# Optimization experiments

Hardware: AMD Instinct MI355X
Metric: run time of the kernel (lower is better)

The kernel has to match this reference:

```python
import jax, jax.numpy as jnp
from jax import lax
import numpy as np

D_MODEL = 1024
BATCH = 4
SEQ = 4096
DEPTH = 1
DEC_BATCH = 32
DEC_SEQ = 32
PAST_LEN = 2048

CHUNK = 64
GDN_HEADS = 4
GDN_DK = 128
GDN_DV = 128
GDN_CONV = 4
ATT_HEADS = 8
ATT_DH = 64
BAND_CHUNKS = 8
WINDOW = BAND_CHUNKS * CHUNK
MAX_REL = 128
D_FF = 2816
FFN_CONV = 3
EPS = 1e-6

GDN_QKV = GDN_HEADS * (2 * GDN_DK + GDN_DV)
GDN_Z = GDN_HEADS * GDN_DV
ATT_W = ATT_HEADS * ATT_DH
MIX_WIDTH = GDN_HEADS * GDN_DV + ATT_W
IN_COLS = GDN_QKV + GDN_Z + 2 * GDN_HEADS + 3 * ATT_W


def rmsnorm(x, w):
    xf = x.astype(jnp.float32)
    y = xf * lax.rsqrt(jnp.mean(xf * xf, axis=-1, keepdims=True) + EPS)
    return (y * w.astype(jnp.float32)).astype(x.dtype)


def l2norm(x):
    xf = x.astype(jnp.float32)
    return xf * lax.rsqrt(jnp.sum(xf * xf, axis=-1, keepdims=True) + EPS)


def causal_dwconv(x, prev, w):
    width = w.shape[0]
    t = x.shape[1]
    xp = jnp.concatenate([prev.astype(x.dtype), x], axis=1)
    out = sum(xp[:, i:i + t] * w[i].astype(x.dtype) for i in range(width))
    return out, xp[:, xp.shape[1] - (width - 1):]


def gated_delta_chunked(q, k, v, g, beta, s0, chunk):
    B, T, H, DK = q.shape
    DV = v.shape[-1]
    N = T // chunk
    f32 = jnp.float32

    def blocks(a):
        a = a.astype(f32).reshape((B, N, chunk) + a.shape[2:])
        return jnp.moveaxis(a, (1, 3), (0, 2))

    q = blocks(q) * (DK ** -0.5)
    k = blocks(k)
    v = blocks(v)
    g = blocks(g)
    beta = blocks(beta)
    G = jnp.cumsum(g, axis=-1)
    incl = jnp.tril(jnp.ones((chunk, chunk), bool))
    strict = jnp.tril(jnp.ones((chunk, chunk), bool), k=-1)
    diff = G[..., :, None] - G[..., None, :]
    gam = jnp.where(incl, jnp.exp(jnp.where(incl, diff, 0.0)), 0.0)
    kb = k * beta[..., None]
    a_mat = jnp.where(strict, jnp.einsum('nbhid,nbhjd->nbhij', kb, k) * gam, 0.0)
    eye = jnp.eye(chunk, dtype=f32)
    rhs = jnp.concatenate([v * beta[..., None], kb * jnp.exp(G)[..., None]], axis=-1)
    sol = lax.linalg.triangular_solve(eye + a_mat, rhs, left_side=True, lower=True, unit_diagonal=True)
    u_blk, w_blk = sol[..., :DV], sol[..., DV:]
    qk = jnp.where(incl, jnp.einsum('nbhid,nbhjd->nbhij', q, k) * gam, 0.0)
    qg = q * jnp.exp(G)[..., None]
    kg = k * jnp.exp(G[..., -1:] - G)[..., None]
    decay_last = jnp.exp(G[..., -1])

    def step(S, xs):
        qg_c, kg_c, u_c, w_c, qk_c, dl = xs
        v_new = u_c - jnp.einsum('bhck,bhkv->bhcv', w_c, S)
        o = jnp.einsum('bhck,bhkv->bhcv', qg_c, S) + jnp.einsum('bhij,bhjv->bhiv', qk_c, v_new)
        S = S * dl[..., None, None] + jnp.einsum('bhck,bhcv->bhkv', kg_c, v_new)
        return S, o

    S, o = lax.scan(step, s0.astype(f32), (qg, kg, u_blk, w_blk, qk, decay_last))
    o = jnp.moveaxis(o, (0, 2), (1, 3)).reshape(B, T, H, DV)
    return o, S


def gated_deltanet(qkv, z, b_raw, a_raw, conv_prev, s0, conv_w, a_log, dt_bias, norm_w, chunk):
    B, T, _ = qkv.shape
    qkv, conv_state = causal_dwconv(qkv, conv_prev, conv_w)
    qkv = jax.nn.silu(qkv)
    q, k, v = jnp.split(qkv, [GDN_HEADS * GDN_DK, 2 * GDN_HEADS * GDN_DK], axis=-1)
    q = l2norm(q.reshape(B, T, GDN_HEADS, GDN_DK))
    k = l2norm(k.reshape(B, T, GDN_HEADS, GDN_DK))
    v = v.reshape(B, T, GDN_HEADS, GDN_DV)
    beta = jax.nn.sigmoid(b_raw.astype(jnp.float32))
    g = -jnp.exp(a_log.astype(jnp.float32)) * jax.nn.softplus(a_raw.astype(jnp.float32) + dt_bias.astype(jnp.float32))
    o, S = gated_delta_chunked(q, k, v, g, beta, s0, chunk)
    o = rmsnorm(o.astype(qkv.dtype), norm_w) * jax.nn.silu(z.reshape(B, T, GDN_HEADS, GDN_DV))
    return o.reshape(B, T, GDN_Z), S.astype(s0.dtype), conv_state


def rel_bias_lookup(table, rel):
    idx = jnp.clip(rel, -MAX_REL, MAX_REL) + MAX_REL
    return table[:, idx].astype(jnp.float32)


def band_attention_prompt(q, k, v, table):
    B, T, H, DH = q.shape
    N = T // CHUNK
    nb = BAND_CHUNKS + 1
    qc = q.reshape(B, N, CHUNK, H, DH)
    pad = jnp.zeros((B, WINDOW, H, DH), k.dtype)
    kc = jnp.concatenate([pad, k], axis=1).reshape(B, N + BAND_CHUNKS, CHUNK, H, DH)
    vc = jnp.concatenate([pad, v], axis=1).reshape(B, N + BAND_CHUNKS, CHUNK, H, DH)
    kband = jnp.concatenate([kc[:, m:m + N] for m in range(nb)], axis=2)
    vband = jnp.concatenate([vc[:, m:m + N] for m in range(nb)], axis=2)
    s = jnp.einsum('bnqhd,bnkhd->bnhqk', qc, kband).astype(jnp.float32) * (DH ** -0.5)
    rel = WINDOW + jnp.arange(CHUNK)[:, None] - jnp.arange(nb * CHUNK)[None, :]
    s = s + rel_bias_lookup(table, rel)[None, None]
    key_pos = (jnp.arange(N)[:, None] - BAND_CHUNKS) * CHUNK + jnp.arange(nb * CHUNK)[None, :]
    s = jnp.where((key_pos >= 0)[None, :, None, None, :], s, -jnp.inf)
    p = jax.nn.softmax(s, axis=-1).astype(v.dtype)
    o = jnp.einsum('bnhqk,bnkhd->bnqhd', p, vband)
    return o.reshape(B, T, H, DH)


def band_attention_sample(q, k_new, v_new, k_cache, v_cache, table):
    T = q.shape[1]
    lc = k_cache.shape[1]
    kk = jnp.concatenate([k_cache.astype(k_new.dtype), k_new], axis=1)
    vv = jnp.concatenate([v_cache.astype(v_new.dtype), v_new], axis=1)
    s = jnp.einsum('bqhd,bkhd->bhqk', q, kk).astype(jnp.float32) * (ATT_DH ** -0.5)
    rel = lc + jnp.arange(T)[:, None] - jnp.arange(lc + T)[None, :]
    s = s + rel_bias_lookup(table, rel)[None]
    p = jax.nn.softmax(s, axis=-1).astype(vv.dtype)
    return jnp.einsum('bhqk,bkhd->bqhd', p, vv)


def hybrid_layer(x, band_cache, s0, qkv_prev, ffn_prev, gdn_chunk, lw):
    (norm_mix_pre, w_in, qkv_conv_w, a_log, dt_bias, gdn_norm_w, rel_bias,
     attn_norm_w, w_out, norm_mix_post, norm_ffn_pre, w_gate_up, ffn_conv_w,
     ffn_conv_b, w_down, norm_ffn_post) = lw
    B, T, _ = x.shape
    u = rmsnorm(x, norm_mix_pre)
    p = u @ w_in
    c0 = GDN_QKV
    c1 = c0 + GDN_Z
    c2 = c1 + GDN_HEADS
    c3 = c2 + GDN_HEADS
    c4 = c3 + ATT_W
    c5 = c4 + ATT_W
    qkv_a, z_a, b_a, a_a, q_b, k_b, v_b = jnp.split(p, [c0, c1, c2, c3, c4, c5], axis=-1)
    o_a, s_new, qkv_state = gated_deltanet(qkv_a, z_a, b_a, a_a, qkv_prev, s0, qkv_conv_w,
                                           a_log, dt_bias, gdn_norm_w, gdn_chunk)
    q_b = q_b.reshape(B, T, ATT_HEADS, ATT_DH)
    k_b = k_b.reshape(B, T, ATT_HEADS, ATT_DH)
    v_b = v_b.reshape(B, T, ATT_HEADS, ATT_DH)
    if band_cache is None:
        o_b = band_attention_prompt(q_b, k_b, v_b, rel_bias)
        keep = min(WINDOW, T)
        k_rows, v_rows = k_b[:, T - keep:], v_b[:, T - keep:]
    else:
        o_b = band_attention_sample(q_b, k_b, v_b, band_cache[0], band_cache[1], rel_bias)
        k_rows, v_rows = k_b, v_b
    o_b = rmsnorm(o_b, attn_norm_w).reshape(B, T, ATT_W)
    mix = jnp.concatenate([o_a, o_b], axis=-1) @ w_out
    x = x + rmsnorm(mix, norm_mix_post)
    u = rmsnorm(x, norm_ffn_pre)
    gate, up = jnp.split(u @ w_gate_up, 2, axis=-1)
    gate, ffn_state = causal_dwconv(gate, ffn_prev, ffn_conv_w)
    h = jax.nn.gelu(gate + ffn_conv_b.astype(gate.dtype), approximate=True) * up
    x = x + rmsnorm(h @ w_down, norm_ffn_post)
    return x, k_rows, v_rows, s_new, qkv_state, ffn_state


def setup_inputs(seed: int = 0) -> dict:
    key = jax.random.key(seed)
    ks = jax.random.split(key, 32)
    f32 = jnp.float32
    lc = min(WINDOW, PAST_LEN)

    def nrm(k, shape, scale):
        return jax.random.normal(k, shape, f32) * scale

    def gain(k, n):
        return 1.0 + 0.01 * jax.random.normal(k, (DEPTH, n), f32)

    dt = jnp.exp(jax.random.uniform(ks[9], (DEPTH, GDN_HEADS), f32, np.log(0.001), np.log(0.1)))
    return {
        'x_prompt': nrm(ks[0], (BATCH, SEQ, D_MODEL), 1.0),
        'x_sample': nrm(ks[1], (DEC_BATCH, DEC_SEQ, D_MODEL), 1.0),
        'cache_band_k': nrm(ks[2], (DEPTH, DEC_BATCH, lc, ATT_HEADS, ATT_DH), 1.0),
        'cache_band_v': nrm(ks[3], (DEPTH, DEC_BATCH, lc, ATT_HEADS, ATT_DH), 1.0),
        'state_delta': nrm(ks[4], (DEPTH, DEC_BATCH, GDN_HEADS, GDN_DK, GDN_DV), 0.1),
        'state_qkv_conv': nrm(ks[5], (DEPTH, DEC_BATCH, GDN_CONV - 1, GDN_QKV), 1.0),
        'state_ffn_conv': nrm(ks[6], (DEPTH, DEC_BATCH, FFN_CONV - 1, D_FF), 1.0),
        'norm_mix_pre': gain(ks[7], D_MODEL),
        'w_in': nrm(ks[8], (DEPTH, D_MODEL, IN_COLS), D_MODEL ** -0.5),
        'qkv_conv_w': nrm(ks[10], (DEPTH, GDN_CONV, GDN_QKV), GDN_CONV ** -0.5),
        'a_log': jnp.log(jax.random.uniform(ks[11], (DEPTH, GDN_HEADS), f32, 1.0, 16.0)),
        'dt_bias': dt + jnp.log(-jnp.expm1(-dt)),
        'gdn_norm_w': gain(ks[12], GDN_DV),
        'rel_bias': nrm(ks[13], (DEPTH, ATT_HEADS, 2 * MAX_REL + 1), 0.1),
        'attn_norm_w': gain(ks[14], ATT_DH),
        'w_out': nrm(ks[15], (DEPTH, MIX_WIDTH, D_MODEL), MIX_WIDTH ** -0.5),
        'norm_mix_post': gain(ks[16], D_MODEL),
        'norm_ffn_pre': gain(ks[17], D_MODEL),
        'w_gate_up': nrm(ks[18], (DEPTH, D_MODEL, 2 * D_FF), D_MODEL ** -0.5),
        'ffn_conv_w': nrm(ks[19], (DEPTH, FFN_CONV, D_FF), FFN_CONV ** -0.5),
        'ffn_conv_b': nrm(ks[20], (DEPTH, D_FF), 0.01),
        'w_down': nrm(ks[21], (DEPTH, D_FF, D_MODEL), D_FF ** -0.5),
        'norm_ffn_post': gain(ks[22], D_MODEL),
    }


def _stack(outs, i):
    return jnp.stack([o[i] for o in outs], axis=0)


def reference(x_prompt, x_sample, cache_band_k, cache_band_v, state_delta, state_qkv_conv,
              state_ffn_conv, norm_mix_pre, w_in, qkv_conv_w, a_log, dt_bias, gdn_norm_w,
              rel_bias, attn_norm_w, w_out, norm_mix_post, norm_ffn_pre, w_gate_up,
              ffn_conv_w, ffn_conv_b, w_down, norm_ffn_post):
    weights = (norm_mix_pre, w_in, qkv_conv_w, a_log, dt_bias, gdn_norm_w, rel_bias,
               attn_norm_w, w_out, norm_mix_post, norm_ffn_pre, w_gate_up, ffn_conv_w,
               ffn_conv_b, w_down, norm_ffn_post)
    xp, xs = x_prompt, x_sample
    bp = xp.shape[0]
    outs_p, outs_s = [], []
    for l in range(DEPTH):
        lw = tuple(w[l] for w in weights)
        s0_p = jnp.zeros((bp, GDN_HEADS, GDN_DK, GDN_DV), xp.dtype)
        qkv0_p = jnp.zeros((bp, GDN_CONV - 1, GDN_QKV), xp.dtype)
        ffn0_p = jnp.zeros((bp, FFN_CONV - 1, D_FF), xp.dtype)
        xp, kp, vp, sp, cqp, cfp = hybrid_layer(xp, None, s0_p, qkv0_p, ffn0_p, CHUNK, lw)
        xs, ksm, vsm, ssm, cqs, cfs = hybrid_layer(
            xs, (cache_band_k[l], cache_band_v[l]), state_delta[l], state_qkv_conv[l],
            state_ffn_conv[l], xs.shape[1], lw)
        outs_p.append((kp, vp, sp, cqp, cfp))
        outs_s.append((ksm, vsm, ssm, cqs, cfs))
# ... rest of the reference not shown
```

## Files before the change

kernel.hip:

```cpp
#include <hip/hip_runtime.h>
#include <cstdio>
#include <cstdint>
namespace pg8 {
#define PG8_LAS __attribute__((address_space(3)))
typedef unsigned short bf16_t;
typedef short bf16x8 __attribute__((ext_vector_type(8)));
typedef float f32x4 __attribute__((ext_vector_type(4)));
typedef unsigned u32x4 __attribute__((ext_vector_type(4)));
constexpr int BM = 256, BK = 64, HALF = 128, HTB = HALF * BK * 2  , STAGE_BYTES = 8 * HTB, NXCD = 8, WGM = 8;

__host__ __device__ __forceinline__ int lds_byte(int r, int c) { const int st = (r >> 4) * 2 + (c >> 5), rr = r & 15, cc = c & 31, ob = rr * 64 + cc * 2; return st * 1024 + (ob ^ (((ob >> 9) & 1) << 5)); }
__host__ __device__ __forceinline__ void stage_rc(int b, int& R, int& C) { const int st = b / 1024, sb = b % 1024, swz = sb ^ (((sb >> 9) & 1) << 5); R = (st >> 1) * 16 + swz / 64; C = (st & 1) * 32 + (swz % 64) / 2; }
__host__ __device__ __forceinline__ int perm32(int rho) { const int n = rho >> 4, i = rho & 15; return 8 * (i >> 2) + 4 * n + (i & 3); }

struct Unit { int pm, pn, kq; };
struct Gemm { const bf16_t* A; const bf16_t* Bt; int M, N, K, ld; };

struct StaticOrder {
    int nM, nN, nwg, G, c;
    __host__ __device__ void init(int M, int N, int G_, int c_) { nM = M / BM; nN = N / BM; nwg = nM * nN; G = G_; c = c_; }
    __host__ __device__ bool next(int i, Unit& u) const {
        const long L = (long)i * G + c; if (L >= nwg) return false;
        int wgid = (int)L; { const int q = nwg / NXCD, r = nwg % NXCD, xcd = wgid % NXCD, off = wgid / NXCD; wgid = (xcd < r ? xcd * (q + 1) : r * (q + 1) + (xcd - r) * q) + off; }
        const int nig = WGM * nN, gid = wgid / nig, fm = gid * WGM, gsz = (nM - fm) < WGM ? (nM - fm) : WGM;
// ... 31 lines not shown
        float sc = 1.f; if (split_cols) { const int t = colt / split_cols; base += (size_t)t * split_stride; colt -= t * split_cols; if (t == 0) sc = scale0; }
        const int col0 = colt + wc * 32 + 8 * fq, bcol0 = u.pn * BM + wc * 32 + 8 * fq;
        f32x4 bv[2][2];
#pragma unroll
        for (int bj = 0; bj < 2; ++bj)
#pragma unroll
            for (int n = 0; n < 2; ++n) bv[bj][n] = bias ? *(const f32x4*)(bias + bcol0 + bj * HALF + 4 * n) : (f32x4){0.f, 0.f, 0.f, 0.f};
#pragma unroll
        for (int ai = 0; ai < 2; ++ai)
#pragma unroll
            for (int m = 0; m < 4; ++m) { bf16_t* rowp = base + (size_t)(row0 + ai * HALF + m * 16) * ldc + col0;
#pragma unroll
                for (int bj = 0; bj < 2; ++bj) { f32x4 v0 = acc[ai][bj][m][0] + bv[bj][0], v1 = acc[ai][bj][m][1] + bv[bj][1];
                    if (ACT == 1) { f32x2 a = gelu_pk((f32x2){v0[0], v0[1]}), b = gelu_pk((f32x2){v0[2], v0[3]}), c = gelu_pk((f32x2){v1[0], v1[1]}), d = gelu_pk((f32x2){v1[2], v1[3]});
                        v0 = (f32x4){a.x, a.y, b.x, b.y}; v1 = (f32x4){c.x, c.y, d.x, d.y}; }
                    v0 = v0 * sc; v1 = v1 * sc; u32x4 w; w.x = cvt_pk_bf16(v0[0], v0[1]); w.y = cvt_pk_bf16(v0[2], v0[3]); w.z = cvt_pk_bf16(v1[0], v1[1]); w.w = cvt_pk_bf16(v1[2], v1[3]);
                    *(u32x4*)(rowp + bj * HALF) = w; } }
    }
};

struct EpiF32 {
    static constexpr bool PERM = false, AFTER_DRAIN = false;
    float* O; int ldc; size_t kq_stride;
    __device__ __forceinline__ void operator()(const f32x4 (&acc)[2][2][4][2], const Unit& u, int wr, int wc, int fr, int fq) const {
        const int row0 = u.pm * BM + wr * 64 + fr, col0 = u.pn * BM + wc * 32 + 4 * fq;
#pragma unroll
        for (int ai = 0; ai < 2; ++ai)
#pragma unroll
            for (int m = 0; m < 4; ++m) { float* rowp = O + (size_t)u.kq * kq_stride + (size_t)(row0 + ai * HALF + m * 16) * ldc + col0;
#pragma unroll
                for (int bj = 0; bj < 2; ++bj)
#pragma unroll
                    for (int n = 0; n < 2; ++n) *(f32x4*)(rowp + bj * HALF + n * 16) = acc[ai][bj][m][n]; }
    }
};

template <class Epi, class Sched, bool ALIGN_EPI = false, bool SP2 = false>
__device__ __forceinline__ void gemm_phase(PG8_LAS unsigned char* lds, const Gemm g, const Sched& S, const Epi& E) {
    const int tid = threadIdx.x, wid = __builtin_amdgcn_readfirstlane(tid >> 6), lane = tid & 63, wr = wid >> 2, wc = wid & 3, fr = lane & 15, fq = lane >> 4;
    const int K = g.K, ld = g.ld, nt = K / BK;
    unsigned voffA[2], voffB[2];
#pragma unroll
    for (int i = 0; i < 2; ++i) { int R, C; stage_rc(tid * 16 + i * 8192, R, C); const int Rb = Epi::PERM ? ((R & ~31) + perm32(R & 31)) : R;
        voffA[i] = (unsigned)(R * ld + C) * 2u; voffB[i] = (unsigned)(Rb * ld + C) * 2u; }
    const size_t kstep = (size_t)(BK * 2);
    const size_t hstep = (size_t)HALF * ld * 2;
    const size_t tstep = 2 * hstep;
    const unsigned ldsw = (unsigned)wid * 1024u;
    const int aoff = lds_byte(wr * 64 + fr, fq * 8), boff = lds_byte(wc * 32 + fr, fq * 8);
#define PG8_SA(b, h) (((b) * 2 + (h)) * HTB)
#define PG8_SB(b, h) ((4 + (b) * 2 + (h)) * HTB)
#define PG8_STAGE(bufoff, gbase, voff) do { _Pragma("unroll") for (int _i = 0; _i < 2; ++_i) \
        __builtin_amdgcn_global_load_lds((const unsigned*)((const char*)(gbase) + (voff)[_i]), (PG8_LAS unsigned*)(lds + (bufoff) + ldsw + _i * 8192), 16, 0, 0); } while (0)
#define PG8_LDA(dst, b, h) do { _Pragma("unroll") for (int m = 0; m < 4; ++m) _Pragma("unroll") for (int k = 0; k < 2; ++k) dst[m][k] = *(const PG8_LAS bf16x8*)(lds + PG8_SA(b, h) + aoff + m * 2048 + k * 1024); } while (0)
#define PG8_LDB(dst, b, h) do { _Pragma("unroll") for (int n = 0; n < 2; ++n) _Pragma("unroll") for (int k = 0; k < 2; ++k) dst[n][k] = *(const PG8_LAS bf16x8*)(lds + PG8_SB(b, h) + boff + n * 2048 + k * 1024); } while (0)
#define PG8_MMA(ai, bj, At, Bt) do { __builtin_amdgcn_s_setprio(1); _Pragma("unroll") for (int m = 0; m < 4; ++m) _Pragma("unroll") for (int n = 0; n < 2; ++n) _Pragma("unroll") for (int k = 0; k < 2; ++k) \
        acc[ai][bj][m][n] = __builtin_amdgcn_mfma_f32_16x16x32_bf16(Bt[n][k], At[m][k], acc[ai][bj][m][n], 0, 0, 0); __builtin_amdgcn_s_setprio(0); } while (0)
#define PG8_WAIT_V(n) asm volatile("s_waitcnt vmcnt(" #n ")" ::: "memory")
#define PG8_WAIT_L(n) asm volatile("s_waitcnt lgkmcnt(" #n ")" ::: "memory")
#define PG8_BAR __builtin_amdgcn_s_barrier()
#define PG8_SCHED __builtin_amdgcn_sched_barrier(0)
    Unit cur, nxt; int ui = 0;
    if (!S.next(0, cur)) return;
    f32x4 acc[2][2][4][2];
#pragma unroll
    for (int a = 0; a < 2; ++a)
// ... 211 lines not shown

__device__ __forceinline__ void p0_transpose_item(const float* W, int ldw, int K, int N, bf16* WT, int row_off, LAS float* scr, int item, int lane) {
    const int nblk = N / 32, kb = item / nblk, nb = item % nblk, k0 = 64 * kb, n0 = 32 * nb;
#pragma unroll 8
    for (int i = 0; i < 32; ++i) { const int kk = 2 * i + (lane >> 5); scr[kk * 33 + (lane & 31)] = W[(size_t)(k0 + kk) * ldw + n0 + (lane & 31)]; }
    LDS_WAIT(); asm volatile("" ::: "memory");
    const int c = lane & 7;
#pragma unroll
    for (int j = 0; j < 4; ++j) { const int n = (lane >> 3) + 8 * j; const LAS float* s = scr + (8 * c) * 33 + n;
        v4u o; o.x = pk2(s[0 * 33], s[1 * 33]); o.y = pk2(s[2 * 33], s[3 * 33]); o.z = pk2(s[4 * 33], s[5 * 33]); o.w = pk2(s[6 * 33], s[7 * 33]);
        *(v4u*)(WT + (size_t)(row_off + n0 + n) * K + k0 + 8 * c) = o; }
    LDS_WAIT(); asm volatile("" ::: "memory");
}

__device__ __forceinline__ void phase_prologue(LAS unsigned char* lds, const float* xp, const float* xs, const float* nw, const float* w_in, const float* w_out, const float* w_gu, const float* w_dn,
                                               unsigned char* ws, int vcu, int G, int tid, int lane, int wave) {
    LAS float* scr = (LAS float*)(lds + wave * 8448);
    LAS float* W8T = (LAS float*)(lds + 67584);
    for (int k = tid; k < 1024; k += 512) {
        const f32x4 a = *(const f32x4*)(w_in + (size_t)k * INC + 2048), b = *(const f32x4*)(w_in + (size_t)k * INC + 2052);
        W8T[0 * 1024 + k] = a.x; W8T[1 * 1024 + k] = a.y; W8T[2 * 1024 + k] = a.z; W8T[3 * 1024 + k] = a.w;
        W8T[4 * 1024 + k] = b.x; W8T[5 * 1024 + k] = b.y; W8T[6 * 1024 + k] = b.z; W8T[7 * 1024 + k] = b.w;
    }
    __syncthreads();
    const int gw = vcu * NWAVES + wave, NGW = G * NWAVES;
    bf16* Win_t = (bf16*)(ws + WS_WIN); bf16* Wout_t = (bf16*)(ws + WS_WOUT); bf16* Wgu_t = (bf16*)(ws + WS_WGU); bf16* Wdn_t = (bf16*)(ws + WS_WDN);
    constexpr int I_A = 16 * 64, I_B = 16 * 48, I_O = 16 * 32, I_GU = 16 * 176, I_DN = 44 * 32;
    constexpr int NITEMS = I_A + I_B + I_O + I_GU + I_DN;
    for (int it = gw; it < NITEMS; it += NGW) {
        int r = it;
        if (r < I_A) { p0_transpose_item(w_in, INC, D, 2048, Win_t, 0, scr, r, lane); continue; } r -= I_A;
        if (r < I_B) { p0_transpose_item(w_in + 2056, INC, D, 1536, Win_t, 2048, scr, r, lane); continue; } r -= I_B;
        if (r < I_O) { p0_transpose_item(w_out, D, D, D, Wout_t, 0, scr, r, lane); continue; } r -= I_O;
        if (r < I_GU) { p0_transpose_item(w_gu, 2 * FF, D, 2 * FF, Wgu_t, 0, scr, r, lane); continue; } r -= I_GU;
        p0_transpose_item(w_dn, D, FF, D, Wdn_t, 0, scr, r, lane);
    }
    bf16* U = (bf16*)(ws + WS_U); float* AB = (float*)(ws + WS_AB);
    for (int m = gw; m < M; m += NGW) {
        const float* xrow = m < MP ? xp + (size_t)m * D : xs + (size_t)(m - MP) * D;
        f32x4 v[4]; float s = 0.f;
#pragma unroll
        for (int j = 0; j < 4; ++j) { v[j] = ((const f32x4*)xrow)[lane + 64 * j]; s += (v[j].x * v[j].x + v[j].y * v[j].y) + (v[j].z * v[j].z + v[j].w * v[j].w); }
        const float rstd = rsq_(wave_sum(s) * (1.f / D) + EPS);
        unsigned long long* o8 = (unsigned long long*)(U + (size_t)m * D) + lane;
#pragma unroll
        for (int j = 0; j < 4; ++j) { const f32x4 g = ((const f32x4*)nw)[lane + 64 * j]; v[j] = v[j] * rstd * g;
            o8[64 * j] = (unsigned long long)pk2(v[j].x, v[j].y) | ((unsigned long long)pk2(v[j].z, v[j].w) << 32); }
        float dv = 0.f;
#pragma unroll
        for (int jj = 0; jj < 8; ++jj) { float acc = 0.f;
#pragma unroll
            for (int j = 0; j < 4; ++j) { const f32x4 w = *(const LAS f32x4*)(W8T + jj * 1024 + 4 * lane + 256 * j); acc += (v[j].x * w.x + v[j].y * w.y) + (v[j].z * w.z + v[j].w * w.w); }
            acc = wave_sum(acc); if (lane == jj) dv = acc; }
        if (lane < 8) AB[(size_t)m * 8 + lane] = dv;
    }
}

__device__ __forceinline__ void phase_copy_outputs(const bf16* P, float* out, int gtid, int nth) {
    for (int e = gtid; e < 4 * 512 * 512; e += nth) { const int b = e >> 18, j = (e >> 9) & 511, c = e & 511; const size_t row = (size_t)(b * SEQ + 3584 + j) * NIN;
        out[O_BKP + e] = bf1(P[row + PC_KB + c]); out[O_BVP + e] = bf1(P[row + PC_VB + c]); }
    for (int e = gtid; e < 32 * 32 * 512; e += nth) { const int r = e >> 9, c = e & 511; const size_t row = (size_t)(MP + r) * NIN;
        out[O_BKS + e] = bf1(P[row + PC_KB + c]); out[O_BVS + e] = bf1(P[row + PC_VB + c]); }
    for (int e = gtid; e < 4 * 3 * 1536; e += nth) { const int b = e / 4608, i = (e / 1536) % 3, c = e % 1536; out[O_QCP + e] = bf1(P[(size_t)(b * SEQ + 4093 + i) * NIN + c]); }
    for (int e = gtid; e < 32 * 3 * 1536; e += nth) { const int b = e / 4608, i = (e / 1536) % 3, c = e % 1536; out[O_QCS + e] = bf1(P[(size_t)(MP + b * 32 + 29 + i) * NIN + c]); }
}

__device__ __forceinline__ bf16x8 pack8(const f32x4& a, const f32x4& b) { const v4u t = {pk2(a[0], a[1]), pk2(a[2], a[3]), pk2(b[0], b[1]), pk2(b[2], b[3])}; return __builtin_bit_cast(bf16x8, t); }
// ... 389 lines not shown
    }
}
__device__ __forceinline__ void phase_rows1(const float* xp, const float* xs, const bf16* mixb, const float* slab, int ns, const float* w_post, const float* w_pre2, float* out, bf16* U, int gw, int NGW, int lane) {
    for (int m = gw; m < M; m += NGW) {
        const float* xrow = m < MP ? xp + (size_t)m * D : xs + (size_t)(m - MP) * D;
        f32x4 v[4], xv[4]; float s = 0.f;
        load_gemm_row(v, mixb, slab, ns, m, lane);
#pragma unroll
        for (int j = 0; j < 4; ++j) { xv[j] = ((const f32x4*)xrow)[lane + 64 * j]; s += (v[j].x * v[j].x + v[j].y * v[j].y) + (v[j].z * v[j].z + v[j].w * v[j].w); }
        const float rstd = rsq_(wave_sum(s) * (1.f / D) + EPS); float s2 = 0.f;
#pragma unroll
        for (int j = 0; j < 4; ++j) { const f32x4 g = ((const f32x4*)w_post)[lane + 64 * j]; v[j] = xv[j] + v[j] * rstd * g; ((f32x4*)(out + (size_t)m * D))[lane + 64 * j] = v[j];
            s2 += (v[j].x * v[j].x + v[j].y * v[j].y) + (v[j].z * v[j].z + v[j].w * v[j].w); }
        const float rstd2 = rsq_(wave_sum(s2) * (1.f / D) + EPS);
        unsigned long long* o8 = (unsigned long long*)(U + (size_t)m * D) + lane;
#pragma unroll
        for (int j = 0; j < 4; ++j) { const f32x4 g = ((const f32x4*)w_pre2)[lane + 64 * j]; const f32x4 t = v[j] * rstd2 * g;
            o8[64 * j] = (unsigned long long)pk2(t.x, t.y) | ((unsigned long long)pk2(t.z, t.w) << 32); }
    }
}
__device__ __forceinline__ void phase_rows2(const bf16* dnb, const float* slab, int ns, const float* w, float* out, int gw, int NGW, int lane) {
    for (int m = gw; m < M; m += NGW) {
        f32x4 v[4]; float s = 0.f;
        load_gemm_row(v, dnb, slab, ns, m, lane);
#pragma unroll
        for (int j = 0; j < 4; ++j) s += (v[j].x * v[j].x + v[j].y * v[j].y) + (v[j].z * v[j].z + v[j].w * v[j].w);
        const float rstd = rsq_(wave_sum(s) * (1.f / D) + EPS);
#pragma unroll
        for (int j = 0; j < 4; ++j) { const f32x4 g = ((const f32x4*)w)[lane + 64 * j]; f32x4* op = (f32x4*)(out + (size_t)m * D) + lane + 64 * j; *op = *op + v[j] * rstd * g; }
    }
}
__device__ __forceinline__ float gelu_tanh(float x) { const float y = 0.7978845608028654f * (x + 0.044715f * x * x * x); const float t = 1.f - 2.f * __builtin_amdgcn_rcpf(1.f + __builtin_amdgcn_exp2f(2.8853900817779268f * y)); return 0.5f * x * (1.f + t); }
__device__ __forceinline__ void unpack8(const v4u t, float (&g)[8]) { g[0] = bflo(t.x); g[1] = bfhi(t.x); g[2] = bflo(t.y); g[3] = bfhi(t.y); g[4] = bflo(t.z); g[5] = bfhi(t.z); g[6] = bflo(t.w); g[7] = bfhi(t.w); }
__device__ __forceinline__ void phase_h(const bf16* Gt, bf16* UP, const float* st_ffn, const float* cw, const float* cb, float* out, int gtid, int nth) {
    constexpr int CG = FF / 8, RB = 16, NRB = M / RB;
    for (int task = gtid; task < NRB * CG; task += nth) {
        const int rb = task / CG, c = (task % CG) * 8; const int m0 = rb * RB;
        const bool smp = m0 >= MP; const int tl = smp ? 32 : SEQ;
        int tpos = smp ? ((m0 - MP) & 31) : (m0 & (SEQ - 1)); const int bsm = smp ? ((m0 - MP) >> 5) : (m0 >> 12);
        float w0[8], w1[8], w2[8], bb[8];
        { const f32x4 a = *(const f32x4*)(cw + c), b2 = *(const f32x4*)(cw + c + 4); w0[0] = a.x; w0[1] = a.y; w0[2] = a.z; w0[3] = a.w; w0[4] = b2.x; w0[5] = b2.y; w0[6] = b2.z; w0[7] = b2.w; }
        { const f32x4 a = *(const f32x4*)(cw + FF + c), b2 = *(const f32x4*)(cw + FF + c + 4); w1[0] = a.x; w1[1] = a.y; w1[2] = a.z; w1[3] = a.w; w1[4] = b2.x; w1[5] = b2.y; w1[6] = b2.z; w1[7] = b2.w; }
        { const f32x4 a = *(const f32x4*)(cw + 2 * FF + c), b2 = *(const f32x4*)(cw + 2 * FF + c + 4); w2[0] = a.x; w2[1] = a.y; w2[2] = a.z; w2[3] = a.w; w2[4] = b2.x; w2[5] = b2.y; w2[6] = b2.z; w2[7] = b2.w; }
        { const f32x4 a = *(const f32x4*)(cb + c), b2 = *(const f32x4*)(cb + c + 4); bb[0] = a.x; bb[1] = a.y; bb[2] = a.z; bb[3] = a.w; bb[4] = b2.x; bb[5] = b2.y; bb[6] = b2.z; bb[7] = b2.w; }
        float g0[8], g1[8];
        if (tpos >= 2) { unpack8(*(const v4u*)(Gt + (size_t)(m0 - 2) * FF + c), g0); unpack8(*(const v4u*)(Gt + (size_t)(m0 - 1) * FF + c), g1); }
        else if (smp) {
#pragma unroll
            for (int e = 0; e < 8; ++e) { g0[e] = st_ffn[((size_t)bsm * 2 + 0) * FF + c + e]; g1[e] = st_ffn[((size_t)bsm * 2 + 1) * FF + c + e]; } }
        else {
#pragma unroll
            for (int e = 0; e < 8; ++e) { g0[e] = 0.f; g1[e] = 0.f; } }
#pragma unroll 8
        for (int i = 0; i < RB; ++i) {
            const int m = m0 + i;
            float g2[8], up[8], hv[8];
            unpack8(*(const v4u*)(Gt + (size_t)m * FF + c), g2); unpack8(*(const v4u*)(UP + (size_t)m * FF + c), up);
#pragma unroll
            for (int e = 0; e < 8; ++e) { const float x = w0[e] * g0[e] + w1[e] * g1[e] + w2[e] * g2[e] + bb[e]; hv[e] = gelu_tanh(x) * up[e]; }
            *(v4u*)(UP + (size_t)m * FF + c) = (v4u){pk2(hv[0], hv[1]), pk2(hv[2], hv[3]), pk2(hv[4], hv[5]), pk2(hv[6], hv[7])};
            if (tpos + i >= tl - 2) { const int k = tpos + i - (tl - 2); float* op = (smp ? out + O_FCS : out + O_FCP) + ((size_t)bsm * 2 + k) * FF + c;
#pragma unroll
                for (int e = 0; e < 8; ++e) op[e] = g2[e]; }
#pragma unroll
            for (int e = 0; e < 8; ++e) { g0[e] = g1[e]; g1[e] = g2[e]; }
        }
    }
}

#ifndef MK_N_LAUNCHES
#define MK_N_LAUNCHES 1
#endif
constexpr int NPH = 11;
constexpr int N_LAUNCHES = MK_N_LAUNCHES;
struct Args { const float* in[23]; float* out; unsigned char* ws; int ph_lo, ph_hi, li, pad; };
__global__ void __launch_bounds__(NWAVES * 64, 2) hybrid_fwd(Args args) {
    extern __shared__ __attribute__((aligned(16))) unsigned char lds_raw[];
    LAS unsigned char* lds = (LAS unsigned char*)lds_raw;
    volatile LAS unsigned* MISC = (volatile LAS unsigned*)(lds + MISC_OFF);
    const int tid = threadIdx.x, lane = tid & 63, wave = __builtin_amdgcn_readfirstlane(tid >> 6);
    const int G = gridDim.x; const int bx = blockIdx.x; const int vcu = (G % 8 == 0) ? (bx % 8) * (G / 8) + bx / 8 : bx;
    unsigned char* ws = args.ws; float* out = args.out;
    gu32* ctl = (gu32*)(ws + WS_CTL);
#define x_prompt (args.in[0])
#define x_sample (args.in[1])
#define cache_k (args.in[2])
#define cache_v (args.in[3])
#define state_delta (args.in[4])
#define state_qkv (args.in[5])
#define state_ffn (args.in[6])
#define norm_mix_pre (args.in[7])
#define w_in (args.in[8])
#define qkv_conv_w (args.in[9])
#define a_log (args.in[10])
#define dt_bias (args.in[11])
#define gdn_norm_w (args.in[12])
#define rel_bias (args.in[13])
#define attn_norm_w (args.in[14])
#define w_out (args.in[15])
#define norm_mix_post (args.in[16])
#define norm_ffn_pre (args.in[17])
#define w_gate_up (args.in[18])
#define ffn_conv_w (args.in[19])
#define ffn_conv_b (args.in[20])
#define w_down (args.in[21])
#define norm_ffn_post (args.in[22])
#define Win_t ((bf16*)(ws + WS_WIN))
#define Wout_t ((bf16*)(ws + WS_WOUT))
#define Wgu_t ((bf16*)(ws + WS_WGU))
#define Wdn_t ((bf16*)(ws + WS_WDN))
#define AB ((float*)(ws + WS_AB))
#define DL ((float*)(ws + WS_DL))
#define U ((bf16*)(ws + WS_U))
#define GQK ((bf16*)(ws + WS_GQK))
#define GS ((bf16*)(ws + WS_GS))
#define P ((bf16*)(ws + WS_P))
#define MIXIN ((bf16*)(ws + WS_MIXIN))
#define MIXB ((bf16*)(ws + WS_P))
#define SLAB1 ((float*)(ws + WS_P + 34 * MiB))
#define DOWNB ((bf16*)(ws + WS_U))
#define SLAB2 ((float*)(ws + WS_G))
#define Gt ((bf16*)(ws + WS_G))
#define UP ((bf16*)(ws + WS_UP))
#define GMAIN ((bf16*)out)

    for (int u = tid; u < 64; u += NWAVES * 64) ((LAS unsigned*)(lds + MISC_OFF))[u] = 0u;
    __syncthreads();
    XcdBarrier bar; bar.bar = (unsigned*)(ctl + CW_BAR); bar.x = 0; bar.st = nullptr;
    if (N_LAUNCHES == 1) bar = xcd_barrier_post((unsigned*)(ctl + CW_BAR), MISC + 8);
#define GRID_BAR() do { if (N_LAUNCHES == 1) xcd_barrier(bar); } while (0)
    const int lo = args.ph_lo, hi_ = args.ph_hi;
#define IN(k) (lo <= (k) && (k) < hi_)
#define BOTH(k) (IN(k) && IN((k) + 1))
    const int gw = vcu * NWAVES + wave, NGW = G * NWAVES, gtid = bx * (NWAVES * 64) + tid, nth = G * NWAVES * 64;

    if (IN(0)) { phase_prologue(lds, x_prompt, x_sample, norm_mix_pre, w_in, w_out, w_gate_up, w_down, ws, vcu, G, tid, lane, wave); if (BOTH(0)) GRID_BAR(); }

    if (IN(1)) {
        pg8::Gemm g{U, Win_t, M, NIN, D, D}; pg8::StaticOrder S; S.init(M, NIN, G, bx);
        pg8::EpiBf16<0> E{P, NIN, nullptr, 0, 0, 1.f};
        pg8::gemm_phase<pg8::EpiBf16<0>, pg8::StaticOrder, true, true>(lds, g, S, E);
        if (BOTH(1)) GRID_BAR();
    }

    if (IN(2)) {
        phase_copy_outputs(P, out, gtid, nth);
        for (int u = bx; u < 1152; u += G) gdn_pre_unit(lds, u, P, AB, state_qkv, qkv_conv_w, a_log, dt_bias, GMAIN, GQK, GS, DL, tid, lane, wave);
        if (BOTH(2)) GRID_BAR();
    }

    if (IN(3)) {
        if (bx < 32) {
            const int sidx = bx & 15, half = bx >> 4; const int b = sidx >> 2, h = sidx & 3; const int u0 = b * 256 + h * 64; const size_t m0 = (size_t)b * SEQ;
            scan_half(lds, half, 64, 64, GMAIN + (size_t)u0 * 32768, 32768, GQK + (size_t)u0 * 4096, 4096, DL + u0, nullptr, out + O_DP + (size_t)(b * 4 + h) * 16384,
                      MIXIN + m0 * D + h * 128, (unsigned)(((size_t)M * D - (m0 * D + h * 128)) * 2), half == 0 ? ctl + 1024 + 64 * sidx : (gu32*)nullptr, tid, lane, wave);
        } else if (bx >= G - 16) {
            const int sidx = bx - (G - 16); const int b = sidx >> 2, h = sidx & 3; const int u0 = b * 256 + h * 64;
            scan_helper(ctl + 1024 + 64 * sidx, GMAIN + (size_t)u0 * 32768, 32768, GQK + (size_t)u0 * 4096, 4096, (float*)(ws + WS_DL + 65536), tid, lane);
        } else {
            for (int hu = bx - 32; hu < 256; hu += (G - 48)) {
                const int su = hu >> 1, half = hu & 1; const int b = su >> 2, h = su & 3; const size_t m0 = (size_t)MP + b * 32; const bf16* base = GS + (size_t)su * 36864;
                scan_half(lds, half, 1, 32, base, 0, base + 32768, 0, DL + 1024 + su, state_delta + (size_t)su * 16384, out + O_DS + (size_t)su * 16384,
                          MIXIN + m0 * D + h * 128, (unsigned)(((size_t)M * D - (m0 * D + h * 128)) * 2), (gu32*)nullptr, tid, lane, wave);
            }
            LAS unsigned char* wl = lds + wave * ATT_WAVE_LDS;
            int bt_h = -1;
            for (int it = (bx - 32) * NWAVES + wave; it < 4352; it += (G - 48) * NWAVES) attn_item(wl, it, bt_h, P, cache_k, cache_v, rel_bias, attn_norm_w, MIXIN, lane);
        }
        if (BOTH(3)) GRID_BAR();
    }

    if (IN(4)) { phase_gdn_finish(P, MIXIN, gdn_norm_w, gw, NGW, lane); if (BOTH(4)) GRID_BAR(); }

    if (IN(5)) {
        { pg8::Gemm g{MIXIN, Wout_t, MP, D, D, D}; pg8::StaticOrder S; S.init(MP, D, G, bx);
          pg8::EpiBf16<0> E{MIXB, D, nullptr, 0, 0, 1.f};
          pg8::gemm_phase<pg8::EpiBf16<0>, pg8::StaticOrder, true, true>(lds, g, S, E); }
        { pg8::Gemm g{MIXIN, Wout_t, M, D, 256, D}; pg8::SplitOrder S; S.init(MP / 256, MS / 256, D / 256, 4, bx);
          pg8::EpiF32 E{SLAB1 - (size_t)MP * D, D, (size_t)MS * D};
          pg8::gemm_phase<pg8::EpiF32, pg8::SplitOrder, true, true>(lds, g, S, E); }
        if (BOTH(5)) GRID_BAR();
    }

    if (IN(6)) { phase_rows1(x_prompt, x_sample, MIXB, SLAB1, 4, norm_mix_post, norm_ffn_pre, out, U, gw, NGW, lane); if (BOTH(6)) GRID_BAR(); }

    if (IN(7)) {
        pg8::Gemm g{U, Wgu_t, M, 2 * FF, D, D}; pg8::StaticOrder S; S.init(M, 2 * FF, G, bx);
        pg8::EpiBf16<0> E{Gt, FF, nullptr, FF, (size_t)M * FF, 1.f};
        pg8::gemm_phase<pg8::EpiBf16<0>, pg8::StaticOrder, true, true>(lds, g, S, E);
        if (BOTH(7)) GRID_BAR();
    }

    if (IN(8)) { phase_h(Gt, UP, state_ffn, ffn_conv_w, ffn_conv_b, out, gtid, nth); if (BOTH(8)) GRID_BAR(); }

    if (IN(9)) {
        { pg8::Gemm g{UP, Wdn_t, MP, D, FF, FF}; pg8::StaticOrder S; S.init(MP, D, G, bx);
          pg8::EpiBf16<0> E{DOWNB, D, nullptr, 0, 0, 1.f};
          pg8::gemm_phase<pg8::EpiBf16<0>, pg8::StaticOrder, true, true>(lds, g, S, E); }
        { pg8::Gemm g{UP, Wdn_t, M, D, 256, FF}; pg8::SplitOrder S; S.init(MP / 256, MS / 256, D / 256, 11, bx);
          pg8::EpiF32 E{SLAB2 - (size_t)MP * D, D, (size_t)MS * D};
          pg8::gemm_phase<pg8::EpiF32, pg8::SplitOrder, true, true>(lds, g, S, E); }
        if (BOTH(9)) GRID_BAR();
    }

    if (IN(10)) phase_rows2(DOWNB, SLAB2, 11, norm_ffn_post, out, gw, NGW, lane);
#undef IN
#undef BOTH
#undef GRID_BAR
}

extern "C" void kernel_launch(void* const* d_in, const int* in_sizes, int n_in, void* d_out, int out_size, void* d_ws, size_t ws_size, hipStream_t stream) {
    static int grid = 0;
    if (grid == 0) {
        if (n_in != 23 || out_size != 23699456 || ws_size < WS_END) { fprintf(stderr, "kernel_launch: unexpected shapes (n_in %d, out %d, ws %zu); nothing launched\n", n_in, out_size, ws_size); grid = -1; return; }
        int dev = 0, cus = 0, per_cu = 0;
        if (hipGetDevice(&dev) != hipSuccess || hipDeviceGetAttribute(&cus, hipDeviceAttributeMultiprocessorCount, dev) != hipSuccess) { grid = -1; return; }
        if (hipFuncSetAttribute((const void*)hybrid_fwd, hipFuncAttributeMaxDynamicSharedMemorySize, LDS_BYTES) != hipSuccess) { fprintf(stderr, "kernel_launch: hipFuncSetAttribute failed\n"); grid = -1; return; }
        if (hipOccupancyMaxActiveBlocksPerMultiprocessor(&per_cu, (const void*)hybrid_fwd, NWAVES * 64, LDS_BYTES) != hipSuccess || per_cu < 1) fprintf(stderr, "kernel_launch: occupancy query reports %d\n", per_cu);
        (void)hipGetLastError();
        grid = cus;
    }
    if (grid < 0) return;
    if (hipMemsetAsync((char*)d_ws + WS_CTL, 0, CTL_ZERO_BYTES, stream) != hipSuccess) { fprintf(stderr, "kernel_launch: memset failed\n"); return; }
    Args a{};
    for (int i = 0; i < 23; ++i) a.in[i] = (const float*)d_in[i];
    a.out = (float*)d_out; a.ws = (unsigned char*)d_ws;
// ... 10 lines not shown
```

Measured before the change: 915.9 us.

## Fuse FFN causal conv and GELU gating into gate/up GEMM epilogue

The gate/up projection epilogue now computes the width-3 causal depthwise conv, GELU and the up-multiply directly from accumulators. It uses DPP row rotations to get neighbouring rows and LDS to exchange tile-boundary rows between waves. The gate/up weight transpose is interleaved into 128-column blocks so each output tile holds matching gate and up columns. Only rows at 256-row tile boundaries are recomputed in a small fixup phase from a side buffer, which removes the full gate/up round trip through memory. The cost is a heavier epilogue with an extra barrier and intricate boundary handling that risks correctness.

```diff
diff --git a/kernel.hip b/kernel.hip
--- a/kernel.hip
+++ b/kernel.hip
@@ -87,6 +87,71 @@
                 for (int bj = 0; bj < 2; ++bj)
 #pragma unroll
                     for (int n = 0; n < 2; ++n) *(f32x4*)(rowp + bj * HALF + n * 16) = acc[ai][bj][m][n]; }
+    }
+};
+__device__ __forceinline__ float dpp_ror(float v, int ctrl_is_2) { return ctrl_is_2 ? __uint_as_float((unsigned)__builtin_amdgcn_update_dpp(0, (int)__float_as_uint(v), 0x122, 0xF, 0xF, false))
+                                                                               : __uint_as_float((unsigned)__builtin_amdgcn_update_dpp(0, (int)__float_as_uint(v), 0x121, 0xF, 0xF, false)); }
+__device__ __forceinline__ float gelu_tanh_f(float x) { const float y = 0.7978845608028654f * (x + 0.044715f * x * x * x); const float t = 1.f - 2.f * __builtin_amdgcn_rcpf(1.f + __builtin_amdgcn_exp2f(2.8853900817779268f * y)); return 0.5f * x * (1.f + t); }
+typedef PG8_LAS float PG8_LAS_F;
+struct EpiGlu {
+    static constexpr bool PERM = true, AFTER_DRAIN = false;
+    bf16_t* H; int ff; const float* cw; const float* cb; bf16_t* SB; float* fcp; float* fcs; int mp; PG8_LAS_F* XB;
+    __device__ __forceinline__ void operator()(const f32x4 (&acc)[2][2][4][2], const Unit& u, int wr, int wc, int fr, int fq) const {
+        const int hl = wc * 32 + 8 * fq, hc = 128 * u.pn + hl;
+        float w0[8], w1[8], w2[8], bb[8];
+#pragma unroll
+        for (int n = 0; n < 2; ++n) { const f32x4 a = *(const f32x4*)(cw + hc + 4 * n), b = *(const f32x4*)(cw + ff + hc + 4 * n), c = *(const f32x4*)(cw + 2 * ff + hc + 4 * n), d = *(const f32x4*)(cb + hc + 4 * n);
+#pragma unroll
+            for (int e = 0; e < 4; ++e) { w0[4 * n + e] = a[e]; w1[4 * n + e] = b[e]; w2[4 * n + e] = c[e]; bb[4 * n + e] = d[e]; } }
+        if (fr >= 14) {
+#pragma unroll
+            for (int ai = 0; ai < 2; ++ai)
+#pragma unroll
+                for (int n = 0; n < 2; ++n) *(PG8_LAS f32x4*)(XB + (((ai * 2 + wr) * 2 + (fr - 14)) * 128 + hl + 4 * n)) = acc[ai][0][3][n];
+        }
+        asm volatile("s_waitcnt lgkmcnt(0)\n\ts_barrier" ::: "memory");
+#pragma unroll
+        for (int ai = 0; ai < 2; ++ai) {
+            float pm1[8], pm2[8];
+            if (wr == 1 || ai == 1) { const PG8_LAS float* src = XB + ((wr == 1 ? ai * 2 + 0 : 0 * 2 + 1) * 2) * 128 + hl;
+#pragma unroll
+                for (int n = 0; n < 2; ++n) { const f32x4 a = *(const PG8_LAS f32x4*)(src + 4 * n), b = *(const PG8_LAS f32x4*)(src + 128 + 4 * n);
+#pragma unroll
+                    for (int e = 0; e < 4; ++e) { pm2[4 * n + e] = a[e]; pm1[4 * n + e] = b[e]; } } }
+            else {
+#pragma unroll
+                for (int c = 0; c < 8; ++c) { pm1[c] = 0.f; pm2[c] = 0.f; } }
+            float q1[8], q2[8];
+#pragma unroll
+            for (int m = 0; m < 4; ++m) {
+                const int row = u.pm * BM + ai * HALF + wr * 64 + m * 16 + fr;
+                float hv[8];
+#pragma unroll
+                for (int c = 0; c < 8; ++c) {
+                    const float g = acc[ai][0][m][c >> 2][c & 3], up = acc[ai][1][m][c >> 2][c & 3];
+                    const float r1 = dpp_ror(g, 0), r2 = dpp_ror(g, 1);
+                    const float g1 = (fr >= 1) ? r1 : (m > 0 ? q1[c] : pm1[c]);
+                    const float g0 = (fr >= 2) ? r2 : (m > 0 ? q2[c] : (fr == 1 ? pm1[c] : pm2[c]));
+                    q1[c] = r1; q2[c] = r2;
+                    hv[c] = gelu_tanh_f(w0[c] * g0 + w1[c] * g1 + w2[c] * g + bb[c]) * up;
+                }
+                u32x4 w; w.x = cvt_pk_bf16(hv[0], hv[1]); w.y = cvt_pk_bf16(hv[2], hv[3]); w.z = cvt_pk_bf16(hv[4], hv[5]); w.w = cvt_pk_bf16(hv[6], hv[7]);
+                *(u32x4*)(H + (size_t)row * ff + hc) = w;
+                const bool t01 = ((m & 1) == 0) && fr < 2, t3031 = ((m & 1) == 1) && fr >= 14;
+                if (t01 || t3031) {
+                    const int slot = t01 ? fr : fr - 12; bf16_t* sp = SB + (((size_t)(row >> 5) * 4 + slot) * 2) * ff + hc;
+                    u32x4 gw; gw.x = cvt_pk_bf16(acc[ai][0][m][0][0], acc[ai][0][m][0][1]); gw.y = cvt_pk_bf16(acc[ai][0][m][0][2], acc[ai][0][m][0][3]); gw.z = cvt_pk_bf16(acc[ai][0][m][1][0], acc[ai][0][m][1][1]); gw.w = cvt_pk_bf16(acc[ai][0][m][1][2], acc[ai][0][m][1][3]);
+                    u32x4 uw; uw.x = cvt_pk_bf16(acc[ai][1][m][0][0], acc[ai][1][m][0][1]); uw.y = cvt_pk_bf16(acc[ai][1][m][0][2], acc[ai][1][m][0][3]); uw.z = cvt_pk_bf16(acc[ai][1][m][1][0], acc[ai][1][m][1][1]); uw.w = cvt_pk_bf16(acc[ai][1][m][1][2], acc[ai][1][m][1][3]);
+                    *(u32x4*)sp = gw; *(u32x4*)(sp + ff) = uw;
+                    if (t3031) {
+                        float* op = nullptr;
+                        if (row >= mp) op = fcs + ((size_t)((row - mp) >> 5) * 2 + (fr - 14)) * ff + hc;
+                        else if ((row & 4095) >= 4094) op = fcp + ((size_t)(row >> 12) * 2 + (fr - 14)) * ff + hc;
+                        if (op) { *(f32x4*)op = acc[ai][0][m][0]; *(f32x4*)(op + 4) = acc[ai][0][m][1]; }
+                    }
+                }
+            }
+        }
     }
 };
 
@@ -364,7 +429,10 @@
         if (r < I_A) { p0_transpose_item(w_in, INC, D, 2048, Win_t, 0, scr, r, lane); continue; } r -= I_A;
         if (r < I_B) { p0_transpose_item(w_in + 2056, INC, D, 1536, Win_t, 2048, scr, r, lane); continue; } r -= I_B;
         if (r < I_O) { p0_transpose_item(w_out, D, D, D, Wout_t, 0, scr, r, lane); continue; } r -= I_O;
-        if (r < I_GU) { p0_transpose_item(w_gu, 2 * FF, D, 2 * FF, Wgu_t, 0, scr, r, lane); continue; } r -= I_GU;
+        if (r < I_GU) { const int blk = r >> 6, sub = r & 63;
+            if (blk < 22) p0_transpose_item(w_gu + 128 * blk, 2 * FF, D, 128, Wgu_t, 256 * blk, scr, sub, lane);
+            else p0_transpose_item(w_gu + FF + 128 * (blk - 22), 2 * FF, D, 128, Wgu_t, 256 * (blk - 22) + 128, scr, sub, lane);
+            continue; } r -= I_GU;
         p0_transpose_item(w_dn, D, FF, D, Wdn_t, 0, scr, r, lane);
     }
     bf16* U = (bf16*)(ws + WS_U); float* AB = (float*)(ws + WS_AB);
@@ -820,39 +888,37 @@
 }
 __device__ __forceinline__ float gelu_tanh(float x) { const float y = 0.7978845608028654f * (x + 0.044715f * x * x * x); const float t = 1.f - 2.f * __builtin_amdgcn_rcpf(1.f + __builtin_amdgcn_exp2f(2.8853900817779268f * y)); return 0.5f * x * (1.f + t); }
 __device__ __forceinline__ void unpack8(const v4u t, float (&g)[8]) { g[0] = bflo(t.x); g[1] = bfhi(t.x); g[2] = bflo(t.y); g[3] = bfhi(t.y); g[4] = bflo(t.z); g[5] = bfhi(t.z); g[6] = bflo(t.w); g[7] = bfhi(t.w); }
-__device__ __forceinline__ void phase_h(const bf16* Gt, bf16* UP, const float* st_ffn, const float* cw, const float* cb, float* out, int gtid, int nth) {
-    constexpr int CG = FF / 8, RB = 16, NRB = M / RB;
-    for (int task = gtid; task < NRB * CG; task += nth) {
-        const int rb = task / CG, c = (task % CG) * 8; const int m0 = rb * RB;
-        const bool smp = m0 >= MP; const int tl = smp ? 32 : SEQ;
-        int tpos = smp ? ((m0 - MP) & 31) : (m0 & (SEQ - 1)); const int bsm = smp ? ((m0 - MP) >> 5) : (m0 >> 12);
-        float w0[8], w1[8], w2[8], bb[8];
-        { const f32x4 a = *(const f32x4*)(cw + c), b2 = *(const f32x4*)(cw + c + 4); w0[0] = a.x; w0[1] = a.y; w0[2] = a.z; w0[3] = a.w; w0[4] = b2.x; w0[5] = b2.y; w0[6] = b2.z; w0[7] = b2.w; }
-        { const f32x4 a = *(const f32x4*)(cw + FF + c), b2 = *(const f32x4*)(cw + FF + c + 4); w1[0] = a.x; w1[1] = a.y; w1[2] = a.z; w1[3] = a.w; w1[4] = b2.x; w1[5] = b2.y; w1[6] = b2.z; w1[7] = b2.w; }
-        { const f32x4 a = *(const f32x4*)(cw + 2 * FF + c), b2 = *(const f32x4*)(cw + 2 * FF + c + 4); w2[0] = a.x; w2[1] = a.y; w2[2] = a.z; w2[3] = a.w; w2[4] = b2.x; w2[5] = b2.y; w2[6] = b2.z; w2[7] = b2.w; }
-        { const f32x4 a = *(const f32x4*)(cb + c), b2 = *(const f32x4*)(cb + c + 4); bb[0] = a.x; bb[1] = a.y; bb[2] = a.z; bb[3] = a.w; bb[4] = b2.x; bb[5] = b2.y; bb[6] = b2.z; bb[7] = b2.w; }
-        float g0[8], g1[8];
-        if (tpos >= 2) { unpack8(*(const v4u*)(Gt + (size_t)(m0 - 2) * FF + c), g0); unpack8(*(const v4u*)(Gt + (size_t)(m0 - 1) * FF + c), g1); }
-        else if (smp) {
-#pragma unroll
-            for (int e = 0; e < 8; ++e) { g0[e] = st_ffn[((size_t)bsm * 2 + 0) * FF + c + e]; g1[e] = st_ffn[((size_t)bsm * 2 + 1) * FF + c + e]; } }
-        else {
-#pragma unroll
-            for (int e = 0; e < 8; ++e) { g0[e] = 0.f; g1[e] = 0.f; } }
-#pragma unroll 8
-        for (int i = 0; i < RB; ++i) {
-            const int m = m0 + i;
-            float g2[8], up[8], hv[8];
-            unpack8(*(const v4u*)(Gt + (size_t)m * FF + c), g2); unpack8(*(const v4u*)(UP + (size_t)m * FF + c), up);
-#pragma unroll
-            for (int e = 0; e < 8; ++e) { const float x = w0[e] * g0[e] + w1[e] * g1[e] + w2[e] * g2[e] + bb[e]; hv[e] = gelu_tanh(x) * up[e]; }
-            *(v4u*)(UP + (size_t)m * FF + c) = (v4u){pk2(hv[0], hv[1]), pk2(hv[2], hv[3]), pk2(hv[4], hv[5]), pk2(hv[6], hv[7])};
-            if (tpos + i >= tl - 2) { const int k = tpos + i - (tl - 2); float* op = (smp ? out + O_FCS : out + O_FCP) + ((size_t)bsm * 2 + k) * FF + c;
-#pragma unroll
-                for (int e = 0; e < 8; ++e) op[e] = g2[e]; }
-#pragma unroll
-            for (int e = 0; e < 8; ++e) { g0[e] = g1[e]; g1[e] = g2[e]; }
-        }
+__device__ __forceinline__ void phase_h_fixup(const bf16* SB, bf16* H, const float* st_ffn, const float* cw, const float* cb, int gtid, int nth) {
+    constexpr int CG = FF / 8;
+    for (int task = gtid; task < 192 * CG; task += nth) {
+        const int R = task / CG, c = (task % CG) * 8;
+        float g0[8], g1[8], g2[8], up[8];
+        int row;
+        if (R < 128) { const int pm = R >> 1, t = R & 1; row = 256 * pm + t; const int grp = row >> 5; const bool prev = (pm & 15) != 0;
+            unpack8(*(const v4u*)(SB + (((size_t)grp * 4 + t) * 2) * FF + c), g2); unpack8(*(const v4u*)(SB + (((size_t)grp * 4 + t) * 2 + 1) * FF + c), up);
+            if (t == 0) { if (prev) { unpack8(*(const v4u*)(SB + (((size_t)(grp - 1) * 4 + 3) * 2) * FF + c), g1); unpack8(*(const v4u*)(SB + (((size_t)(grp - 1) * 4 + 2) * 2) * FF + c), g0); }
+                          else {
+#pragma unroll
+                              for (int e = 0; e < 8; ++e) { g1[e] = 0.f; g0[e] = 0.f; } } }
+            else { unpack8(*(const v4u*)(SB + (((size_t)grp * 4 + 0) * 2) * FF + c), g1);
+                   if (prev) unpack8(*(const v4u*)(SB + (((size_t)(grp - 1) * 4 + 3) * 2) * FF + c), g0);
+                   else {
+#pragma unroll
+                       for (int e = 0; e < 8; ++e) g0[e] = 0.f; } }
+        } else { const int sR = R - 128, bs = sR >> 1, t = sR & 1; row = MP + 32 * bs + t; const int grp = row >> 5;
+            unpack8(*(const v4u*)(SB + (((size_t)grp * 4 + t) * 2) * FF + c), g2); unpack8(*(const v4u*)(SB + (((size_t)grp * 4 + t) * 2 + 1) * FF + c), up);
+            const float* s0 = st_ffn + ((size_t)bs * 2 + 0) * FF + c; const float* s1 = st_ffn + ((size_t)bs * 2 + 1) * FF + c;
+            if (t == 0) {
+#pragma unroll
+                for (int e = 0; e < 8; ++e) { g0[e] = s0[e]; g1[e] = s1[e]; } }
+            else { unpack8(*(const v4u*)(SB + (((size_t)grp * 4 + 0) * 2) * FF + c), g1);
+#pragma unroll
+                for (int e = 0; e < 8; ++e) g0[e] = s1[e]; }
+        }
+        float hv[8];
+#pragma unroll
+        for (int e = 0; e < 8; ++e) { const float x = cw[c + e] * g0[e] + cw[FF + c + e] * g1[e] + cw[2 * FF + c + e] * g2[e] + cb[c + e]; hv[e] = gelu_tanh(x) * up[e]; }
+        *(v4u*)(H + (size_t)row * FF + c) = (v4u){pk2(hv[0], hv[1]), pk2(hv[2], hv[3]), pk2(hv[4], hv[5]), pk2(hv[6], hv[7])};
     }
 }
 
@@ -908,7 +974,7 @@
 #define SLAB1 ((float*)(ws + WS_P + 34 * MiB))
 #define DOWNB ((bf16*)(ws + WS_U))
 #define SLAB2 ((float*)(ws + WS_G))
-#define Gt ((bf16*)(ws + WS_G))
+#define SBUF ((bf16*)(ws + WS_G))
 #define UP ((bf16*)(ws + WS_UP))
 #define GMAIN ((bf16*)out)
 
@@ -974,12 +1040,12 @@
 
     if (IN(7)) {
         pg8::Gemm g{U, Wgu_t, M, 2 * FF, D, D}; pg8::StaticOrder S; S.init(M, 2 * FF, G, bx);
-        pg8::EpiBf16<0> E{Gt, FF, nullptr, FF, (size_t)M * FF, 1.f};
-        pg8::gemm_phase<pg8::EpiBf16<0>, pg8::StaticOrder, true, true>(lds, g, S, E);
+        pg8::EpiGlu E{UP, FF, ffn_conv_w, ffn_conv_b, SBUF, out + O_FCP, out + O_FCS, MP, (pg8::PG8_LAS_F*)(lds + 131072)};
+        pg8::gemm_phase<pg8::EpiGlu, pg8::StaticOrder, true, true>(lds, g, S, E);
         if (BOTH(7)) GRID_BAR();
     }
 
-    if (IN(8)) { phase_h(Gt, UP, state_ffn, ffn_conv_w, ffn_conv_b, out, gtid, nth); if (BOTH(8)) GRID_BAR(); }
+    if (IN(8)) { phase_h_fixup(SBUF, UP, state_ffn, ffn_conv_w, ffn_conv_b, gtid, nth); if (BOTH(8)) GRID_BAR(); }
 
     if (IN(9)) {
         { pg8::Gemm g{UP, Wdn_t, MP, D, FF, FF}; pg8::StaticOrder S; S.init(MP, D, G, bx);
```

Result: faster. 879.1 us (-4.0%).
